# Performance work log

Measured on AMD Instinct MI355X. Metric: run time of the kernel, lower is better.

Reference implementation:

```python
import math
import jax
import jax.numpy as jnp
from jax import lax

D_MODEL = 1024
BATCH = 4
SEQ = 4096
DEPTH = 4
DEC_BATCH = 32
DEC_SEQ = 64
PAST_LEN = 2048

CHUNK = 64
Q_BLOCK = 128
H_A = 8
DN = 64
DR = 32
DV = 64
Q_RANK = 256
KV_RANK = 128
ROPE_THETA = 10000.0
MLA_SCALE = 1.0 / math.sqrt(DN + DR)
H_B = 8
N_B = 64
D_B = H_B * N_B
W_RANK = 64
A_RANK = 64
G_RANK = 128
D_MIX = H_A * DV + D_B
D_SHIFT = 3 * D_B + W_RANK + A_RANK + G_RANK
D_IN = Q_RANK + KV_RANK + DR + D_SHIFT
N_MEM = 256
MEM_HEADS = 4
MEM_HD = D_MODEL // MEM_HEADS
D_FF = 2816
EPS = 1e-6
GN_EPS = 64e-5
NEG_INF = -1e30


def rmsnorm(x, g):
    xf = x.astype(jnp.float32)
    y = xf * lax.rsqrt(jnp.mean(xf * xf, axis=-1, keepdims=True) + EPS)
    return (y * g.astype(jnp.float32)).astype(x.dtype)


def swiglu_half(x, g, w_gate, w_up, w_down):
    h = rmsnorm(x, g)
    return x + 0.5 * ((jax.nn.silu(h @ w_gate) * (h @ w_up)) @ w_down)


def rope(x, pos):
    half = DR // 2
    inv = ROPE_THETA ** (-jnp.arange(half, dtype=jnp.float32) / half)
    ang = pos.astype(jnp.float32)[:, None] * inv[None, :]
    shp = (1, pos.shape[0]) + (1,) * (x.ndim - 3) + (half,)
    cos = jnp.cos(ang).reshape(shp)
    sin = jnp.sin(ang).reshape(shp)
    xf = x.astype(jnp.float32)
    x1, x2 = xf[..., :half], xf[..., half:]
    return jnp.concatenate([x1 * cos - x2 * sin, x1 * sin + x2 * cos], axis=-1).astype(x.dtype)


def mla_block(q_lat, q_rope, q_pos, c_kv, k_rope, k_pos):
    s = (jnp.einsum('bqhc,bkc->bhqk', q_lat, c_kv)
         + jnp.einsum('bqhr,bkr->bhqk', q_rope, k_rope)).astype(jnp.float32) * MLA_SCALE
    limit = (q_pos // CHUNK + 1) * CHUNK
    mask = k_pos[None, :] < limit[:, None]
    s = jnp.where(mask[None, None], s, NEG_INF)
    p = jax.nn.softmax(s, axis=-1).astype(c_kv.dtype)
    return jnp.einsum('bhqk,bkc->bqhc', p, c_kv)


def wkv_scan(r, w, k, v, kk, a, s0):
    def step(S, inp):
        r_t, w_t, k_t, v_t, kk_t, a_t = inp
        sa = jnp.einsum('bhvk,bhk->bhv', S, -kk_t)
        S = (S * w_t[:, :, None, :] + sa[..., None] * (kk_t * a_t)[:, :, None, :]
             + v_t[..., None] * k_t[:, :, None, :])
        return S, jnp.einsum('bhvk,bhk->bhv', S, r_t)
    tm = lambda z: jnp.moveaxis(z, 1, 0)
    S, y = lax.scan(step, s0.astype(jnp.float32), (tm(r), tm(w), tm(k), tm(v), tm(kk), tm(a)))
    return S, jnp.moveaxis(y, 0, 1)


def token_mixer(h, pos, k_pos, ckv_past, krope_past, wkv0, shift0, lp):
    f32 = jnp.float32
    b, t, _ = h.shape
    proj = h @ lp['w_in']
    c_q, c_kv, k_r, p_b = jnp.split(proj, [Q_RANK, Q_RANK + KV_RANK, Q_RANK + KV_RANK + DR], axis=-1)
    q = (rmsnorm(c_q, lp['q_norm']) @ lp['w_uq']).reshape(b, t, H_A, DN + DR)
    q_rope = rope(q[..., DN:], pos)
    q_lat = jnp.einsum('bthd,hcd->bthc', q[..., :DN], lp['w_uk'])
    c_kv = rmsnorm(c_kv, lp['kv_norm'])
    k_r = rope(k_r, pos)
    if ckv_past is None:
        ckv_all, kr_all = c_kv, k_r
    else:
        ckv_all = jnp.concatenate([ckv_past, c_kv], axis=1)
        kr_all = jnp.concatenate([krope_past, k_r], axis=1)
    if t > Q_BLOCK:
        nb = t // Q_BLOCK
        to_blocks = lambda z: jnp.moveaxis(z.reshape((b, nb, Q_BLOCK) + z.shape[2:]), 1, 0)
        o = lax.map(lambda args: mla_block(args[0], args[1], args[2], ckv_all, kr_all, k_pos),
                    (to_blocks(q_lat), to_blocks(q_rope), pos.reshape(nb, Q_BLOCK)))
        o_lat = jnp.moveaxis(o, 0, 1).reshape(b, t, H_A, KV_RANK)
    else:
        o_lat = mla_block(q_lat, q_rope, pos, ckv_all, kr_all, k_pos)
    y_a = jnp.einsum('bthc,hcv->bthv', o_lat, lp['w_uv']).reshape(b, t, H_A * DV)
    prev = jnp.concatenate([shift0, p_b[:, :-1]], axis=1)
    xs = p_b + lp['shift_mu'] * (prev - p_b)
    r, k, v, xw, xa, xg = jnp.split(
        xs, [D_B, 2 * D_B, 3 * D_B, 3 * D_B + W_RANK, 3 * D_B + W_RANK + A_RANK], axis=-1)
    z = (lp['w0'] + jnp.tanh(xw) @ lp['w_up']).astype(f32)
    decay = jnp.exp(-jnp.exp(-jax.nn.softplus(-z) - 0.5))
    a = jax.nn.sigmoid((lp['a0'] + xa @ lp['a_up']).astype(f32))
    g = jax.nn.sigmoid(xg) @ lp['g_up']
    heads = lambda u: u.astype(f32).reshape(b, t, H_B, N_B)
    r_h, k_h, v_h, a_h, w_h = heads(r), heads(k), heads(v), heads(a), heads(decay)
    kk = k_h * lp['k_k'].astype(f32).reshape(H_B, N_B)
    kk = kk * lax.rsqrt(jnp.sum(kk * kk, axis=-1, keepdims=True) + 1e-12)
    k_h = k_h * (1.0 + (a_h - 1.0) * lp['k_a'].astype(f32).reshape(H_B, N_B))
    wkv, y = wkv_scan(r_h, w_h, k_h, v_h, kk, a_h, wkv0)
    mu = jnp.mean(y, axis=-1, keepdims=True)
    var = jnp.mean(jnp.square(y - mu), axis=-1, keepdims=True)
    y = ((y - mu) * lax.rsqrt(var + GN_EPS) * lp['gn_gain'].astype(f32).reshape(H_B, N_B)
         + lp['gn_bias'].astype(f32).reshape(H_B, N_B))
    y = y + jnp.sum(r_h * k_h * lp['r_k'].astype(f32), axis=-1, keepdims=True) * v_h
    y_b = y.reshape(b, t, D_B).astype(h.dtype) * g
    out = jnp.concatenate([y_a, y_b], axis=-1) @ lp['w_out']
    return out, c_kv, k_r, wkv.astype(wkv0.dtype), p_b[:, -1:]


def mem_kv(mem, lp):
    b = mem.shape[0]
    m = rmsnorm(mem, lp['mem_kv_norm'])
    mk = (m @ lp['w_mk']).reshape(b, N_MEM, MEM_HEADS, MEM_HD)
    mv = (m @ lp['w_mv']).reshape(b, N_MEM, MEM_HEADS, MEM_HD)
    return mk, mv


def mem_attend(x, mk, mv, lp):
    b, t, _ = x.shape
    h = rmsnorm(x, lp['xattn_norm'])
    q = (h @ lp['w_mq']).reshape(b, t, MEM_HEADS, MEM_HD)
    s = jnp.einsum('bqhd,bmhd->bhqm', q, mk).astype(jnp.float32) / math.sqrt(MEM_HD)
    p = jax.nn.softmax(s, axis=-1).astype(x.dtype)
    o = jnp.einsum('bhqm,bmhd->bqhd', p, mv).reshape(b, t, D_MODEL)
    return x + o @ lp['w_mo']


def layer(x, pos, k_pos, ckv_past, krope_past, wkv0, shift0, mk, mv, lp):
    x = swiglu_half(x, lp['ffn1_norm'], lp['ffn1_w_gate'], lp['ffn1_w_up'], lp['ffn1_w_down'])
    y, c_kv, k_r, wkv, shift = token_mixer(rmsnorm(x, lp['mix_norm']), pos, k_pos,
                                           ckv_past, krope_past, wkv0, shift0, lp)
    x = x + y
    x = mem_attend(x, mk, mv, lp)
    x = swiglu_half(x, lp['ffn2_norm'], lp['ffn2_w_gate'], lp['ffn2_w_up'], lp['ffn2_w_down'])
    return x, c_kv, k_r, wkv, shift


def setup_inputs(seed: int = 0) -> dict:
    key = jax.random.key(seed)
    keys = jax.random.split(key, 64)
    ctr = [0]

    def nrm(shape, scale):
        kk = keys[ctr[0]]
        ctr[0] += 1
        return scale * jax.random.normal(kk, shape, jnp.float32)

    def gain(shape):
        return 1.0 + nrm(shape, 0.05)

    L, D = DEPTH, D_MODEL
    return {
        'x_prompt': nrm((BATCH, SEQ, D), 1.0),
        'x_sample': nrm((DEC_BATCH, DEC_SEQ, D), 1.0),
        'mem_prompt': nrm((BATCH, N_MEM, D), 1.0),
        'cache_ckv': nrm((L, DEC_BATCH, PAST_LEN, KV_RANK), 1.0),
        'cache_krope': nrm((L, DEC_BATCH, PAST_LEN, DR), 1.0),
        'cache_mem_k': nrm((L, DEC_BATCH, N_MEM, MEM_HEADS, MEM_HD), 1.0),
        'cache_mem_v': nrm((L, DEC_BATCH, N_MEM, MEM_HEADS, MEM_HD), 1.0),
        'state_wkv': nrm((L, DEC_BATCH, H_B, N_B, N_B), 0.5),
        'state_shift': nrm((L, DEC_BATCH, 1, D_SHIFT), 1.0),
        'ffn1_norm': gain((L, D)),
        'ffn1_w_gate': nrm((L, D, D_FF), D ** -0.5),
        'ffn1_w_up': nrm((L, D, D_FF), D ** -0.5),
        'ffn1_w_down': nrm((L, D_FF, D), D_FF ** -0.5),
        'mix_norm': gain((L, D)),
        'w_in': nrm((L, D, D_IN), D ** -0.5),
        'q_norm': gain((L, Q_RANK)),
        'w_uq': nrm((L, Q_RANK, H_A * (DN + DR)), Q_RANK ** -0.5),
        'kv_norm': gain((L, KV_RANK)),
        'w_uk': nrm((L, H_A, KV_RANK, DN), KV_RANK ** -0.5),
        'w_uv': nrm((L, H_A, KV_RANK, DV), KV_RANK ** -0.5),
        'shift_mu': jax.nn.sigmoid(nrm((L, D_SHIFT), 1.0)),
        'w0': -2.0 + nrm((L, D_B), 0.5),
        'w_up': nrm((L, W_RANK, D_B), 0.5 * W_RANK ** -0.5),
        'a0': nrm((L, D_B), 0.5),
        'a_up': nrm((L, A_RANK, D_B), A_RANK ** -0.5),
        'g_up': nrm((L, G_RANK, D_B), G_RANK ** -0.5),
        'k_k': 0.85 + nrm((L, D_B), 0.05),
        'k_a': 1.0 + nrm((L, D_B), 0.05),
        'r_k': nrm((L, H_B, N_B), 0.1),
        'gn_gain': gain((L, D_B)),
        'gn_bias': nrm((L, D_B), 0.02),
        'w_out': nrm((L, D_MIX, D), D_MIX ** -0.5),
        'xattn_norm': gain((L, D)),
        'mem_kv_norm': gain((L, D)),
        'w_mq': nrm((L, D, D), D ** -0.5),
        'w_mk': nrm((L, D, D), D ** -0.5),
        'w_mv': nrm((L, D, D), D ** -0.5),
        'w_mo': nrm((L, D, D), D ** -0.5),
        'ffn2_norm': gain((L, D)),
        'ffn2_w_gate': nrm((L, D, D_FF), D ** -0.5),
        'ffn2_w_up': nrm((L, D, D_FF), D ** -0.5),
        'ffn2_w_down': nrm((L, D_FF, D), D_FF ** -0.5),
        'final_norm': gain((D,)),
    }


def reference(x_prompt, x_sample, mem_prompt, cache_ckv, cache_krope, cache_mem_k, cache_mem_v,
              state_wkv, state_shift, ffn1_norm, ffn1_w_gate, ffn1_w_up, ffn1_w_down, mix_norm, w_in,
              q_norm, w_uq, kv_norm, w_uk, w_uv, shift_mu, w0, w_up, a0, a_up, g_up, k_k, k_a, r_k,
              gn_gain, gn_bias, w_out, xattn_norm, mem_kv_norm, w_mq, w_mk, w_mv, w_mo,
              ffn2_norm, ffn2_w_gate, ffn2_w_up, ffn2_w_down, final_norm):
    b_p = x_prompt.shape[0]
    t_s = x_sample.shape[1]
    pos_p = jnp.arange(x_prompt.shape[1], dtype=jnp.int32)
    pos_s = PAST_LEN + jnp.arange(t_s, dtype=jnp.int32)
    kpos_s = jnp.arange(PAST_LEN + t_s, dtype=jnp.int32)
    wkv_zero = jnp.zeros((b_p, H_B, N_B, N_B), x_prompt.dtype)
    shift_zero = jnp.zeros((b_p, 1, D_SHIFT), x_prompt.dtype)
    xp, xs = x_prompt, x_sample
    ckv_p, kr_p, mk_p, mv_p, wkv_p, sh_p = [], [], [], [], [], []
    ckv_s, kr_s, wkv_s, sh_s = [], [], [], []
    for l in range(DEPTH):
        lp = {
            'ffn1_norm': ffn1_norm[l], 'ffn1_w_gate': ffn1_w_gate[l], 'ffn1_w_up': ffn1_w_up[l],
            'ffn1_w_down': ffn1_w_down[l], 'mix_norm': mix_norm[l], 'w_in': w_in[l],
            'q_norm': q_norm[l], 'w_uq': w_uq[l], 'kv_norm': kv_norm[l], 'w_uk': w_uk[l],
# ... rest of the reference not shown
```

## Files before the change

### kernel.hip

```cpp
#include <hip/hip_runtime.h>
#include <hip/hip_cooperative_groups.h>
#include <stdint.h>
#include <stdio.h>
namespace cg = cooperative_groups;

typedef unsigned short u16;
using bf16x8 = __attribute__((ext_vector_type(8))) short;
using f32x4 = __attribute__((ext_vector_type(4))) float;
using f32x16 = __attribute__((ext_vector_type(16))) float;

#ifndef REP_WHICH
#define REP_WHICH 0
#endif
#ifndef PROBE_REP
#define PROBE_REP 0
#endif
#ifndef PROBE_MASK
#define PROBE_MASK 0x3ff
#endif
#ifndef N_LAUNCH_PER_PHASE
#define N_LAUNCH_PER_PHASE 0
#endif

constexpr int TP = 16384, TS = 2048, T = TP + TS, NL = 4;
// ... 548 lines not shown
      s[2] = fma_s(sa, S##b.z, fma_s(s[2], S##w.z, mul_s(S##v, S##k.z))); \
      s[3] = fma_s(sa, S##b.w, fma_s(s[3], S##w.w, mul_s(S##v, S##k.w))); \
      float y = dpp_sum16(fma_s(s[1], S##r.y, mul_s(s[0], S##r.x)) + fma_s(s[3], S##r.w, mul_s(s[2], S##r.z))); \
      ykeep = (sub == ((st_) & 15)) ? y : ykeep; } while (0)
    float4 Ar, Aw, Ak, Aq, Ab, Br, Bw, Bk, Bq, Bb, Cr, Cw, Ck, Cq, Cb, Dr, Dw, Dk, Dq, Db;
    float Av, Bv, Cv, Dv, ykeep = 0.f;
    SC_LD(A, 0); SC_LD(B, 1); SC_LD(C, 2);
    for (int st = 0; st < 64; st += 4) {
      SC_LD(D, st + 3); SC_STEP(A, st);
      SC_LD(A, st + 4); SC_STEP(B, st + 1);
      SC_LD(B, st + 5); SC_STEP(C, st + 2);
      SC_LD(C, st + 6); SC_STEP(D, st + 3);
      if ((st & 15) == 12) YB[(size_t)(g0 + c0 + (st - 12) + sub) * 512 + il] = ykeep;
    }
  }
#undef SC_LD
#undef SC_STEP
#undef SC_GLOAD
#undef SC_GL1
#undef SC_ST1
  *(float4*)(Sout + i * 64 + j0) = make_float4(s[0], s[1], s[2], s[3]);
}

constexpr int LS = 68;
constexpr int LBUF = 64 * LS;
constexpr int LH = 72;

__device__ __forceinline__ void split8(const float* x, bf16x8& hi, bf16x8& lo) {
  union { bf16x8 v; unsigned u[4]; } H, Lo;
#pragma unroll
  for (int j = 0; j < 4; ++j) {
    const unsigned h = pack2(x[2 * j], x[2 * j + 1]);
    H.u[j] = h;
    Lo.u[j] = pack2(x[2 * j] - __uint_as_float(h << 16), x[2 * j + 1] - __uint_as_float(h & 0xffff0000u));
  }
  hi = H.v; lo = Lo.v;
}
template <int AM, int AK, int BKS, int BN, bool SPLIT = true>
__device__ __forceinline__ void mm64(const float* A, const float* B, f32x4 (&acc)[2], int m0, int n0, int lane) {
  const int lr = lane & 15, lq = lane >> 4;
#pragma unroll
  for (int ks = 0; ks < 2; ++ks) {
    const int k0 = ks * 32 + lq * 8;
    float a[8];
    if (AK == 1) {
      float4 x0 = *(const float4*)(A + (m0 + lr) * AM + k0), x1 = *(const float4*)(A + (m0 + lr) * AM + k0 + 4);
      a[0] = x0.x; a[1] = x0.y; a[2] = x0.z; a[3] = x0.w; a[4] = x1.x; a[5] = x1.y; a[6] = x1.z; a[7] = x1.w;
    } else {
#pragma unroll
      for (int j = 0; j < 8; ++j) a[j] = A[(m0 + lr) * AM + (k0 + j) * AK];
    }
    bf16x8 ah, al;
    if (SPLIT) split8(a, ah, al);
    else { union { bf16x8 v; unsigned u[4]; } H; for (int j = 0; j < 4; ++j) H.u[j] = pack2(a[2 * j], a[2 * j + 1]); ah = H.v; al = H.v; }
#pragma unroll
    for (int nt = 0; nt < 2; ++nt) {
      const int n = n0 + nt * 16 + lr;
      float b[8];
      if (BKS == 1) {
        float4 x0 = *(const float4*)(B + n * BN + k0), x1 = *(const float4*)(B + n * BN + k0 + 4);
        b[0] = x0.x; b[1] = x0.y; b[2] = x0.z; b[3] = x0.w; b[4] = x1.x; b[5] = x1.y; b[6] = x1.z; b[7] = x1.w;
      } else {
#pragma unroll
        for (int j = 0; j < 8; ++j) b[j] = B[(k0 + j) * BKS + n * BN];
      }
      if (SPLIT) {
        bf16x8 bh, bl; split8(b, bh, bl);
        acc[nt] = __builtin_amdgcn_mfma_f32_16x16x32_bf16(ah, bh, acc[nt], 0, 0, 0);
        acc[nt] = __builtin_amdgcn_mfma_f32_16x16x32_bf16(ah, bl, acc[nt], 0, 0, 0);
        acc[nt] = __builtin_amdgcn_mfma_f32_16x16x32_bf16(al, bh, acc[nt], 0, 0, 0);
      } else {
        union { bf16x8 v; unsigned u[4]; } Bh;
#pragma unroll
        for (int j = 0; j < 4; ++j) Bh.u[j] = pack2(b[2 * j], b[2 * j + 1]);
        acc[nt] = __builtin_amdgcn_mfma_f32_16x16x32_bf16(ah, Bh.v, acc[nt], 0, 0, 0);
      }
    }
  }
}
#define MM_ZERO(acc) do { acc[0] = f32x4{0.f, 0.f, 0.f, 0.f}; acc[1] = f32x4{0.f, 0.f, 0.f, 0.f}; } while (0)
#define MM_FOREACH(acc, BODY) do { _Pragma("unroll") for (int nt_ = 0; nt_ < 2; ++nt_) _Pragma("unroll") for (int rg_ = 0; rg_ < 4; ++rg_) { \
    const int m = m0 + lq * 4 + rg_, n = n0 + nt_ * 16 + lr; const float val = acc[nt_][rg_]; BODY } } while (0)

__device__ __forceinline__ void cprep_item(KPR p, int grow0, int h, int cid) {
  extern __shared__ __attribute__((aligned(16))) char smem[];
  float* B0 = (float*)smem; float* B1 = B0 + LBUF; float* B2 = B1 + LBUF; float* B3 = B2 + LBUF;
  float* B4 = B3 + LBUF; float* B5 = B4 + LBUF; float* B6 = B5 + LBUF; float* B7 = B6 + LBUF;
  float* wC = (float*)(smem + 139264);
  const int tid = tidx(), wid = tid >> 6, lane = tid & 63, lr = lane & 15, lq = lane >> 4;
  const int m0 = (wid >> 1) * 16, n0 = (wid & 1) * 32;
  const float* WB = (const float*)(p.ws + W_WB) + h * 64; const float* KKB = (const float*)(p.ws + W_KKB) + h * 64;
  const float* BB = (const float*)(p.ws + W_BB) + h * 64; const float* KB = (const float*)(p.ws + W_KB) + h * 64;
  const float* RB = (const float*)(p.ws + W_RB) + h * 64; const float* VB = (const float*)(p.ws + W_VB) + h * 64;
  f32x4 acc[2];
  __syncthreads();
#pragma unroll
  for (int q = 0; q < 2; ++q) {
    const int e = tid + q * NTHR, t = e >> 4, c4 = (e & 15) * 4;
    const size_t gi = (size_t)(grow0 + t) * 512 + c4;
    *(float4*)(B0 + t * LS + c4) = *(const float4*)(WB + gi);
    float4 kk = *(const float4*)(KKB + gi);
    *(float4*)(B1 + t * LS + c4) = make_float4(-kk.x, -kk.y, -kk.z, -kk.w);
    *(float4*)(B2 + t * LS + c4) = *(const float4*)(BB + gi);
    *(float4*)(B3 + t * LS + c4) = *(const float4*)(KB + gi);
    *(float4*)(B4 + t * LS + c4) = *(const float4*)(RB + gi);
  }
  __syncthreads();
  {
    const int j = tid & 63, sg = tid >> 6;
    float wv[8];
#pragma unroll
    for (int u = 0; u < 8; ++u) wv[u] = B0[(sg * 8 + u) * LS + j];
#pragma unroll
    for (int u = 1; u < 8; ++u) wv[u] *= wv[u - 1];
    float* segp = B5;
    segp[sg * 64 + j] = wv[7];
    __syncthreads();
    float pre = 1.f;
    for (int u = 0; u < sg; ++u) pre *= segp[u * 64 + j];
#pragma unroll
    for (int u = 0; u < 8; ++u) B0[(sg * 8 + u) * LS + j] = wv[u] * pre;
    if (sg == 7) wC[j] = wv[7] * pre;
  }
  __syncthreads();
  for (int e = tid; e < 4096; e += NTHR) {
    const int t = e >> 6, j = e & 63, o = t * LS + j;
    const float wt = B0[o], wp = t ? B0[o - LS] : 1.f, iw = 1.f / wt;
    B1[o] *= wp; B2[o] *= iw; B3[o] *= iw; B4[o] *= wt;
  }
  __syncthreads();
  MM_ZERO(acc); mm64<LS, 1, 1, LS>(B2, B1, acc, m0, n0, lane);
  MM_FOREACH(acc, { const float v = m < n ? val : 0.f; B5[m * LS + n] = v; B6[m * LS + n] = v + (m == n ? 1.f : 0.f); });
  __syncthreads();
  MM_ZERO(acc); mm64<LS, 1, LS, 1>(B5, B5, acc, m0, n0, lane);
  MM_FOREACH(acc, { B7[m * LS + n] = val; });
  __syncthreads();
  for (int it = 0; it < 5; ++it) {
    MM_ZERO(acc); mm64<LS, 1, LS, 1>(B6, B7, acc, m0, n0, lane);
    f32x4 acc2[2]; MM_ZERO(acc2);
    if (it < 4) mm64<LS, 1, LS, 1>(B7, B7, acc2, m0, n0, lane);
    __syncthreads();
    MM_FOREACH(acc, { B6[m * LS + n] += val; });
    if (it < 4) MM_FOREACH(acc2, { B7[m * LS + n] = val; });
    __syncthreads();
  }
  MM_ZERO(acc); mm64<1, LS, LS, 1>(B1, B6, acc, m0, n0, lane);
  MM_FOREACH(acc, { B5[m * LS + n] = val; });
  MM_ZERO(acc); mm64<LS, 1, 1, LS>(B3, B1, acc, m0, n0, lane);
  MM_FOREACH(acc, { B0[m * LS + n] = m < n ? val : 0.f; });
  __syncthreads();
  MM_ZERO(acc); mm64<LS, 1, LS, 1>(B0, B6, acc, m0, n0, lane);
  MM_FOREACH(acc, { B7[m * LS + n] = val; });
  __syncthreads();
  MM_ZERO(acc); mm64<LS, 1, 1, LS, false>(B2, B4, acc, m0, n0, lane);
  {
    f32x4 acc2[2]; MM_ZERO(acc2); mm64<LS, 1, 1, LS, false>(B3, B4, acc2, m0, n0, lane);
    __syncthreads();
    MM_FOREACH(acc, { B0[m * LS + n] = m <= n ? val : 0.f; });
    MM_FOREACH(acc2, { B1[m * LS + n] = m <= n ? val : 0.f; });
  }
  __syncthreads();
  {
    u16* RRT = (u16*)(p.ws + W_CRR) + (size_t)cid * 4096;
    MM_ZERO(acc); mm64<1, LS, 1, LS, false>(B0, B5, acc, m0, n0, lane);
    MM_FOREACH(acc, { RRT[m * 64 + n] = f2bf(val + B4[m * LS + n]); });
    MM_ZERO(acc); mm64<LS, 1, LS, 1, false>(B7, B0, acc, m0, n0, lane);
    MM_FOREACH(acc, { B6[m * LS + n] = val + B1[m * LS + n]; });
  }
  __syncthreads();
  for (int e = tid; e < 4096; e += NTHR) {
    const int t = e >> 6, j = e & 63, o = t * LS + j;
    const float wc = wC[j];
    B2[o] *= wc; B3[o] *= wc;
  }
#pragma unroll
  for (int q = 0; q < 2; ++q) {
    const int e = tid + q * NTHR, t = e >> 4, c4 = (e & 15) * 4;
    *(float4*)(B4 + t * LS + c4) = *(const float4*)(VB + (size_t)(grow0 + t) * 512 + c4);
  }
  __syncthreads();
  {
    float* YB = (float*)(p.ws + W_YB) + h * 64;
    MM_ZERO(acc); mm64<1, LS, LS, 1, false>(B6, B4, acc, m0, n0, lane);
    MM_FOREACH(acc, { YB[(size_t)(grow0 + m) * 512 + n] = val; });
    u16* PT = (u16*)(p.ws + W_CPT) + (size_t)cid * 4096;
    MM_ZERO(acc); mm64<1, LS, 1, LS, false>(B2, B5, acc, m0, n0, lane);
    MM_FOREACH(acc, { PT[m * 64 + n] = f2bf(val + (m == n ? wC[m] : 0.f)); });
    MM_ZERO(acc); mm64<LS, 1, LS, 1, false>(B7, B2, acc, m0, n0, lane);
    MM_FOREACH(acc, { B0[m * LS + n] = val + B3[m * LS + n]; });
  }
  __syncthreads();
  {
    float* CQ = (float*)(p.ws + W_CQ) + (size_t)cid * 4096;
    MM_ZERO(acc); mm64<1, LS, LS, 1, false>(B4, B0, acc, m0, n0, lane);
    MM_FOREACH(acc, { CQ[m * 64 + n] = val; });
  }
}

__device__ __forceinline__ void phase_cprep(KPR p) {
  for (int id = blockIdx.x; id < 2304; id += gridDim.x) {
    if (id < 2048) { int b = id >> 9, h = (id >> 6) & 7, c = id & 63; cprep_item(p, b * 4096 + c * 64, h, id); }
    else { int k = id - 2048; cprep_item(p, TP + (k >> 3) * 64, k & 7, id); }
  }
}

__device__ __forceinline__ void cseq_item(KPR p, int g0, int h, int nch, int cid0, const float* S0, float* Sout) {
  extern __shared__ __attribute__((aligned(16))) char smem[];
  float* Sf = (float*)smem;
  float* Qf = Sf + LBUF;
  float* Yf = Qf + LBUF;
  u16* Rb = (u16*)(Yf + LBUF);
  u16* Pb = Rb + 64 * LH;
  const int tid = tidx(), wid = tid >> 6, lane = tid & 63, lr = lane & 15, lq = lane >> 4;
  const int m0 = (wid >> 1) * 16, n0 = (wid & 1) * 32;
  float* YB = (float*)(p.ws + W_YB) + h * 64;
  const u16* RRT = (const u16*)(p.ws + W_CRR) + (size_t)cid0 * 4096;
  const u16* PT = (const u16*)(p.ws + W_CPT) + (size_t)cid0 * 4096;
  const float* CQ = (const float*)(p.ws + W_CQ) + (size_t)cid0 * 4096;
  __syncthreads();
  for (int e = tid; e < 4096; e += NTHR) { const int i = e >> 6, j = e & 63; Sf[i * LS + j] = S0 ? S0[e] : 0.f; }
  const int hr = tid >> 3, hc = (tid & 7) * 8;
  const int f0t = tid >> 4, f0c = (tid & 15) * 4;
  uint4 pr, pp; float4 q0, q1, y0, y1;
#define CS_LOAD(c_) do { \
    pr = *(const uint4*)(RRT + (size_t)(c_) * 4096 + hr * 64 + hc); pp = *(const uint4*)(PT + (size_t)(c_) * 4096 + hr * 64 + hc); \
    q0 = *(const float4*)(CQ + (size_t)(c_) * 4096 + f0t * 64 + f0c); q1 = *(const float4*)(CQ + (size_t)(c_) * 4096 + (f0t + 32) * 64 + f0c); \
    y0 = *(const float4*)(YB + (size_t)(g0 + (c_) * 64 + f0t) * 512 + f0c); y1 = *(const float4*)(YB + (size_t)(g0 + (c_) * 64 + f0t + 32) * 512 + f0c); } while (0)
  CS_LOAD(0);
  for (int c = 0; c < nch; ++c) {
    __syncthreads();
    *(uint4*)(Rb + hr * LH + hc) = pr; *(uint4*)(Pb + hr * LH + hc) = pp;
    *(float4*)(Qf + f0t * LS + f0c) = q0; *(float4*)(Qf + (f0t + 32) * LS + f0c) = q1;
    *(float4*)(Yf + f0t * LS + f0c) = y0; *(float4*)(Yf + (f0t + 32) * LS + f0c) = y1;
    __syncthreads();
    if (c + 1 < nch) CS_LOAD(c + 1);
    f32x4 ay[2], as[2]; MM_ZERO(ay); MM_ZERO(as);
#pragma unroll
    for (int ks = 0; ks < 2; ++ks) {
      const int k0 = ks * 32 + lq * 8;
      const bf16x8 ra = *(const bf16x8*)(Rb + (m0 + lr) * LH + k0);
      float sa[8];
      { float4 x0 = *(const float4*)(Sf + (m0 + lr) * LS + k0), x1 = *(const float4*)(Sf + (m0 + lr) * LS + k0 + 4);
        sa[0] = x0.x; sa[1] = x0.y; sa[2] = x0.z; sa[3] = x0.w; sa[4] = x1.x; sa[5] = x1.y; sa[6] = x1.z; sa[7] = x1.w; }
      bf16x8 sah, sal; split8(sa, sah, sal);
#pragma unroll
      for (int nt = 0; nt < 2; ++nt) {
        const int n = n0 + nt * 16 + lr;
        float sb[8];
        { float4 x0 = *(const float4*)(Sf + n * LS + k0), x1 = *(const float4*)(Sf + n * LS + k0 + 4);
          sb[0] = x0.x; sb[1] = x0.y; sb[2] = x0.z; sb[3] = x0.w; sb[4] = x1.x; sb[5] = x1.y; sb[6] = x1.z; sb[7] = x1.w; }
        bf16x8 sbh, sbl; split8(sb, sbh, sbl);
        ay[nt] = __builtin_amdgcn_mfma_f32_16x16x32_bf16(ra, sbh, ay[nt], 0, 0, 0);
        ay[nt] = __builtin_amdgcn_mfma_f32_16x16x32_bf16(ra, sbl, ay[nt], 0, 0, 0);
        const bf16x8 pb = *(const bf16x8*)(Pb + n * LH + k0);
        as[nt] = __builtin_amdgcn_mfma_f32_16x16x32_bf16(sah, pb, as[nt], 0, 0, 0);
        as[nt] = __builtin_amdgcn_mfma_f32_16x16x32_bf16(sal, pb, as[nt], 0, 0, 0);
      }
    }
    MM_FOREACH(ay, { YB[(size_t)(g0 + c * 64 + m) * 512 + n] = val + Yf[m * LS + n]; });
    __syncthreads();
    MM_FOREACH(as, { Sf[m * LS + n] = val + Qf[m * LS + n]; });
  }
#undef CS_LOAD
  __syncthreads();
  for (int e = tid; e < 4096; e += NTHR) { const int i = e >> 6, j = e & 63; Sout[e] = Sf[i * LS + j]; }
}

__device__ __forceinline__ void phase_yfin(KPR p, int l) {
  const int tid = tidx(), wid = tid >> 6, lane = tid & 63;
  const float* YB = (const float*)(p.ws + W_YB); const float* RB = (const float*)(p.ws + W_RB); const float* KB = (const float*)(p.ws + W_KB);
  const float* VB = (const float*)(p.ws + W_VB); const u16* GB = (const u16*)(p.ws + W_GB); u16* AO = (u16*)(p.ws + W_AO);
  const float* rk = p.in[I_RK] + l * 512; const float* gng = p.in[I_GNG] + l * 512; const float* gnb = p.in[I_GNB] + l * 512;
  for (int g = blockIdx.x * 8 + wid; g < T; g += gridDim.x * 8) {
#pragma unroll 2
    for (int h = 0; h < 8; ++h) {
      size_t i = (size_t)g * 512 + h * 64 + lane;
      float y = YB[i];
      float mu = wave_sum(y) * (1.f / 64.f);
      float dlt = y - mu;
      float var = wave_sum(dlt * dlt) * (1.f / 64.f);
      float bon = wave_sum(RB[i] * KB[i] * rk[h * 64 + lane]);
      float v = dlt * rsqrtf(var + 64e-5f) * gng[h * 64 + lane] + gnb[h * 64 + lane] + bon * VB[i];
      AO[(size_t)g * 1536 + 1024 + h * 64 + lane] = f2bf(v * bf2f(GB[i]));
    }
  }
// ... 265 lines not shown
    for (int idx = vb * NTHR + tid; idx < 32 * 4 * 256 * 32; idx += nvb * NTHR) {
      int d8 = idx & 31, m = (idx >> 5) & 255, h = (idx >> 13) & 3, b = idx >> 15;
      const float* s = cmk + ((size_t)(b * 256 + m) * 4 + h) * 256 + d8 * 8;
      float4 a = *(const float4*)s, c = *(const float4*)(s + 4);
      uint4 o; o.x = pack2(a.x, a.y); o.y = pack2(a.z, a.w); o.z = pack2(c.x, c.y); o.w = pack2(c.z, c.w);
      *(uint4*)(MKS + (size_t)idx * 8) = o;
    }
    tconv_v(MVTS, 256, 32768, 256, vb, nvb, [=](int k, int n) { return cmv[((size_t)((n >> 10) * 256 + k) * 4 + ((n >> 8) & 3)) * 256 + (n & 255)]; });
  }
}

__device__ __forceinline__ void mla_sub(KPR p, int b, int c, int half) {
  const u16* QB = (const u16*)(p.ws + W_QB); u16* AO = (u16*)(p.ws + W_AO);
  size_t tok = (size_t)b * 4096 + c * 64 + half * 32;
  attn_item<160, 128, 8>(QB + tok * 1280, 160, 256, (const u16*)(p.ws + W_KP) + (size_t)b * 4096 * 160, 160,
                         (const u16*)(p.ws + W_VTP) + (size_t)b * 128 * 4096, 4096, (c + 1) * 64, AO + tok * 1536, 1536);
}
__device__ __forceinline__ void phase_mix(KPR p, int l, int mode = 0) {
  extern __shared__ __attribute__((aligned(16))) char smem[];
  int* sItem = (int*)(smem + SMEM_ITEM);
  int* cnt = (int*)(p.ws + W_CNT) + l + mode * 8;
  for (;;) {
    __syncthreads();
    if (threadIdx.x == 0) *sItem = atomicAdd(cnt, 1);
    __syncthreads();
    int it = *sItem;
    if (it >= 864) break;
    if (mode == 2 && (it < 32 || it >= 608)) continue;
    if (it < 32) {
      int b = it >> 3, h = it & 7;
      cseq_item(p, b * 4096, h, 64, (b * 8 + h) * 64, nullptr, p.out + OO_WKVP + ((size_t)(l * 4 + b) * 8 + h) * 4096);
    } else if (it < 608) {
      int k = it - 32;
      if (k >= 248 && k < 312) {
        int j = k - 248; int b = j >> 1, half = j & 1;
        const u16* QB = (const u16*)(p.ws + W_QB); u16* AO = (u16*)(p.ws + W_AO);
        size_t tok = (size_t)TP + b * 64 + half * 32;
        attn_item<160, 128, 8>(QB + tok * 1280, 160, 256, (const u16*)(p.ws + W_KS) + (size_t)b * 2112 * 160, 160,
                               (const u16*)(p.ws + W_VTS) + (size_t)b * 128 * 2112, 2112, 2112, AO + tok * 1536, 1536);
      } else {
        if (k >= 312) k -= 64;
        int c = 63 - (k >> 3), b = (k >> 1) & 3, half = k & 1;
        mla_sub(p, b, c, half);
      }
    } else {
      int k = it - 608; int b = k >> 3, h = k & 7;
      cseq_item(p, TP + b * 64, h, 1, 2048 + k, p.in[I_SWKV] + ((size_t)(l * 32 + b) * 8 + h) * 4096,
                p.out + OO_WKVS + ((size_t)(l * 32 + b) * 8 + h) * 4096);
    }
  }
}

__device__ __forceinline__ void xattn_item(KPR p, int l, int it) {
  const u16* QX = (const u16*)(p.ws + W_QX); u16* XO = (u16*)(p.ws + W_XO);
  if (it < 256) {
    int b = it >> 6, h = (it >> 4) & 3, qt = it & 15;
    size_t tok = (size_t)b * 4096 + qt * 256;
    for (int hv = 0; hv < 2; ++hv)
      attn_item<256, 128, 1>(QX + tok * 1024 + h * 256, 1024, 256, (const u16*)(p.ws + W_MKP) + (size_t)((l * 4 + b) * 4 + h) * 65536, 256,
                             (const u16*)(p.ws + W_MVTP) + (size_t)((l * 4 + b) * 4 + h) * 65536 + hv * 128 * 256, 256, 256, XO + tok * 1024 + h * 256 + hv * 128, 1024);
  } else {
    int k = it - 256; int b = k >> 2, h = k & 3;
    size_t tok = (size_t)TP + b * 64;
    for (int hv = 0; hv < 2; ++hv)
      attn_item<256, 128, 1>(QX + tok * 1024 + h * 256, 1024, 64, (const u16*)(p.ws + W_MKS) + (size_t)(b * 4 + h) * 65536, 256,
                             (const u16*)(p.ws + W_MVTS) + (size_t)(b * 4 + h) * 65536 + hv * 128 * 256, 256, 256, XO + tok * 1024 + h * 256 + hv * 128, 1024);
  }
}

constexpr int CH_NST = 10;
__device__ __forceinline__ void phase_chain(KPR p, int ci, int dup = 0) {
  extern __shared__ __attribute__((aligned(16))) char smem[];
  int* sItem = (int*)(smem + SMEM_ITEM);
  int* CT = (int*)(p.ws + W_CNT) + dup * 8192;
  const float rc = dup ? 0.f : 1.f;
  int* q = CT + 3800 + ci; int* xa = CT + 72 + ci; int* oa = CT + 80 + ci;
  int* cnt = CT + 128 + ci * CH_NST * 72;
  int* stamp = CT + 4096 + ci * CH_NST * 72;
  int* G = CT + 8000 + ci; int* xast = CT + 8010 + ci; int* oast = CT + 8020 + ci;
  int lastG = 0;
  const bool hasTail = ci >= 1, hasHead = ci < NL;
  const int lt = ci - 1, lh = ci;
  const int e0 = hasTail ? 288 : 0, e1 = e0 + (hasTail ? 288 : 0), e2 = e1 + (hasTail ? 384 : 0), e3 = e2 + (hasTail ? 288 : 0),
            e4 = e3 + (hasTail ? 1584 : 0), e5 = e4 + (hasTail ? 288 : 0), e6 = e5 + (hasHead ? 1584 : 0), e7 = e6 + (hasHead ? 288 : 0),
            e8 = e7 + (hasHead ? 224 : 0), e9 = e8 + (hasHead ? 648 : 0);
  float* X = (float*)(p.ws + W_X); u16* XB = (u16*)(p.ws + W_XB); float* SSQ = (float*)(p.ws + W_SSQ); u16* ACT = (u16*)(p.ws + W_ACT);
  const int grp = blockIdx.x & 7;
  int nxt = 0;
  if (tidx() == 0) nxt = atomicAdd(q + grp * 8, 1) * 8 + grp;
  for (;;) {
    const int tid = tidx();
    if (tid == 0) {
      const int it = nxt;
      if (it < e9) {
        int st, idx;
        if (it < e0) { st = 0; idx = it; } else if (it < e1) { st = 1; idx = it - e0; } else if (it < e2) { st = 2; idx = it - e1; }
        else if (it < e3) { st = 3; idx = it - e2; } else if (it < e4) { st = 4; idx = it - e3; } else if (it < e5) { st = 5; idx = it - e4; }
        else if (it < e6) { st = 6; idx = it - e5; } else if (it < e7) { st = 7; idx = it - e6; } else if (it < e8) { st = 8; idx = it - e7; }
        else { st = 9; idx = it - e8; }
        int pm = 0, pn = 0;
        if (st == 2) pm = idx < 256 ? ((idx >> 6) * 16 + (idx & 15)) : (64 + ((idx - 256) >> 4));
        else if (st != 8) tile_map(idx, 72, (st == 4 || st == 6) ? 22 : (st == 9 ? 9 : 4), pm, pn);
        const int* c1 = nullptr; const int* c2 = nullptr;
        switch (st) {
          case 1: c1 = stamp + 0 * 72 + pm; break;
          case 2: c1 = stamp + 1 * 72 + pm; break;
          case 3: c1 = stamp + 2 * 72 + pm; break;
          case 4: c1 = stamp + 3 * 72 + pm; c2 = xast; break;
          case 5: c1 = stamp + 4 * 72 + pm; break;
          case 6: if (hasTail) c1 = stamp + 5 * 72 + pm; break;
          case 7: c1 = stamp + 6 * 72 + pm; break;
          case 8: if (hasTail) c1 = xast; break;
          case 9: c1 = stamp + 7 * 72 + pm; if (hasTail) c2 = oast; break;
          default: break;
        }
        if (dup) { c1 = nullptr; c2 = nullptr; }
        int s1 = 0, s2 = 0;
        if (c1) while ((s1 = __hip_atomic_load(c1, __ATOMIC_RELAXED, __HIP_MEMORY_SCOPE_AGENT)) == 0) __builtin_amdgcn_s_sleep(4);
        if (c2) while ((s2 = __hip_atomic_load(c2, __ATOMIC_RELAXED, __HIP_MEMORY_SCOPE_AGENT)) == 0) __builtin_amdgcn_s_sleep(4);
        if ((s1 > s2 ? s1 : s2) >= lastG) {
          const int g = __hip_atomic_load(G, __ATOMIC_RELAXED, __HIP_MEMORY_SCOPE_AGENT);
          __builtin_amdgcn_fence(__ATOMIC_ACQUIRE, "agent");
          asm volatile("s_waitcnt vmcnt(0)" ::: "memory");
          lastG = g;
        }
        sItem[1] = st; sItem[2] = idx; sItem[3] = pm; sItem[4] = pn;
      }
      sItem[0] = it;
    }
    __syncthreads();
    if (sItem[0] >= e9) break;
    const int st = sItem[1], idx = sItem[2], pm = sItem[3], pn = sItem[4];
    if (tid == 0) nxt = atomicAdd(q + grp * 8, 1) * 8 + grp;
    if (dup && !((PROBE_MASK >> st) & 1)) { __syncthreads(); continue; }
    const u16* WTt = (const u16*)(p.ws + W_WT) + (size_t)(lt < 0 ? 0 : lt) * WE_LAYER;
    const u16* WTh = (const u16*)(p.ws + W_WT) + (size_t)(lh >= NL ? 0 : lh) * WE_LAYER;
    switch (st) {
      case 0: gemm_tile((const u16*)(p.ws + W_AO), WTt + WE_OUT, 1536, pm, pn, EpiRes{X, XB, SSQ, rc}); break;
      case 1: gemm_tile(XB, WTt + WE_MQ, 1024, pm, pn, EpiScaleBf{SSQ, (u16*)(p.ws + W_QX), 1024}); break;
      case 2: xattn_item(p, lt, idx); break;
      case 3: gemm_tile((const u16*)(p.ws + W_XO), WTt + WE_MO, 1024, pm, pn, EpiRes{X, XB, SSQ, rc}); break;
      case 4: gemm_tile(XB, WTt + WE_GU2, 1024, pm, pn, EpiGU{SSQ, ACT}); break;
      case 5: gemm_tile(ACT, WTt + WE_D2, DFF, pm, pn, EpiRes{X, XB, SSQ, 0.5f * rc}); break;
      case 6: gemm_tile(XB, WTh + WE_GU1, 1024, pm, pn, EpiGU{SSQ, ACT}); break;
      case 7: gemm_tile(ACT, WTh + WE_D1, DFF, pm, pn, EpiRes{X, XB, SSQ, 0.5f * rc}); break;
      case 8: conv_caches(p, lh, idx, 224); break;
      default: gemm_tile(XB, WTh + WE_IN, 1024, pm, pn, EpiScaleBf{SSQ, (u16*)(p.ws + W_PROJ), DINP}); break;
    }
    asm volatile("s_waitcnt vmcnt(0)" ::: "memory");
    __syncthreads();
    if (tidx() == 64) {
      __builtin_amdgcn_fence(__ATOMIC_RELEASE, "agent");
      asm volatile("s_waitcnt vmcnt(0)" ::: "memory");
      atomicAdd(G, 1);
      const int full = (st == 4 || st == 6) ? 22 : (st == 9 ? 9 : (st == 2 ? (pm < 64 ? 4 : 16) : 4));
      if (atomicAdd(cnt + st * 72 + pm, 1) + 1 == full)
        __hip_atomic_store(stamp + st * 72 + pm, __hip_atomic_load(G, __ATOMIC_RELAXED, __HIP_MEMORY_SCOPE_AGENT), __ATOMIC_RELAXED, __HIP_MEMORY_SCOPE_AGENT);
      if (st == 2 && atomicAdd(xa, 1) + 1 == 384)
        __hip_atomic_store(xast, __hip_atomic_load(G, __ATOMIC_RELAXED, __HIP_MEMORY_SCOPE_AGENT), __ATOMIC_RELAXED, __HIP_MEMORY_SCOPE_AGENT);
      if (st == 0 && atomicAdd(oa, 1) + 1 == 288)
        __hip_atomic_store(oast, __hip_atomic_load(G, __ATOMIC_RELAXED, __HIP_MEMORY_SCOPE_AGENT), __ATOMIC_RELAXED, __HIP_MEMORY_SCOPE_AGENT);
    }
  }
}

__device__ __forceinline__ void phase_final(KPR p) {
  const int tid = tidx(), wid = tid >> 6, lane = tid & 63;
  const float* X = (const float*)(p.ws + W_X); const float* fn = p.in[I_FN];
  for (int g = blockIdx.x * 8 + wid; g < T; g += gridDim.x * 8) {
    float4 v[4]; float ss = 0.f;
#pragma unroll
    for (int i = 0; i < 4; ++i) { v[i] = *(const float4*)(X + (size_t)g * 1024 + i * 256 + lane * 4); ss += v[i].x * v[i].x + v[i].y * v[i].y + v[i].z * v[i].z + v[i].w * v[i].w; }
    ss = wave_sum(ss);
    float rs = rsqrtf(ss * (1.f / 1024.f) + 1e-6f);
#pragma unroll
    for (int i = 0; i < 4; ++i) {
      float4 gn = *(const float4*)(fn + i * 256 + lane * 4);
      *(float4*)(p.out + OO_Y + (size_t)g * 1024 + i * 256 + lane * 4) = make_float4(v[i].x * rs * gn.x, v[i].y * rs * gn.y, v[i].z * rs * gn.z, v[i].w * rs * gn.w);
    }
  }
}

constexpr int NPL = 6;
constexpr int N_PHASES = 3 + NPL * NL + 1;

__device__ __forceinline__ void run_phase(KPR p, int ph) {
  if (ph == 0) { phase_init(p); return; }
  if (ph == 1) {
    for (int l = 0; l < NL; ++l) {
      const u16* WT = (const u16*)(p.ws + W_WT) + (size_t)l * WE_LAYER;
      gemm_phase((const u16*)(p.ws + W_MB), WT + WE_MK, 1024, 4, 4, (2 * l) * 16,
                 EpiMem<false>{p.out + OO_MKP + (size_t)l * 1048576, (u16*)(p.ws + W_MKP) + (size_t)l * 16 * 65536});
      gemm_phase((const u16*)(p.ws + W_MB), WT + WE_MV, 1024, 4, 4, (2 * l + 1) * 16,
                 EpiMem<true>{p.out + OO_MVP + (size_t)l * 1048576, (u16*)(p.ws + W_MVTP) + (size_t)l * 16 * 65536});
    }
    return;
  }
  if (ph == 2) { phase_chain(p, 0); if (PROBE_REP & 1) { cg::this_grid().sync(); phase_chain(p, 0, 1); } return; }
  if (ph == N_PHASES - 1) { if (PROBE_REP & 64) for (int i = 0; i < 40; ++i) cg::this_grid().sync(); phase_final(p); return; }
  const int l = (ph - 3) / NPL, s = (ph - 3) % NPL;
  const u16* WT = (const u16*)(p.ws + W_WT) + (size_t)l * WE_LAYER;
  switch (s) {
    case 0: phase_prep(p, l); if (PROBE_REP & 2) { cg::this_grid().sync(); phase_prep(p, l); } break;
    case 1:
      gemm_phase((const u16*)(p.ws + W_CQB), WT + WE_Q, 256, 72, 5, 0, EpiQ{(u16*)(p.ws + W_QB), (const float2*)(p.ws + W_ROPE)});
      gemm_phase((const u16*)(p.ws + W_A2), WT + WE_RW, 256, 72, 6, 360,
                 EpiRW{p.in[I_W0] + l * 512, p.in[I_A0] + l * 512, p.in[I_KA] + l * 512, p.ws});
      break;
    case 2: phase_cprep(p); if (PROBE_REP & 8) { cg::this_grid().sync(); phase_cprep(p); } break;
    case 3: phase_mix(p, l, 0); if (PROBE_REP & 16) { cg::this_grid().sync(); phase_mix(p, l, 2); } break;
    case 4: phase_yfin(p, l); if (PROBE_REP & 32) { cg::this_grid().sync(); phase_yfin(p, l); } break;
    default: phase_chain(p, l + 1); if (PROBE_REP & 1) { cg::this_grid().sync(); phase_chain(p, l + 1, 1); } break;
  }
}

__device__ __forceinline__ void grid_barrier(int* CT, int gen) {
  asm volatile("s_waitcnt vmcnt(0)" ::: "memory");
  __syncthreads();
  if (tidx() == 0) {
    __builtin_amdgcn_fence(__ATOMIC_RELEASE, "agent");
    asm volatile("s_waitcnt vmcnt(0)" ::: "memory");
    int* grpc = CT + 15000 + (blockIdx.x & 7) * 32;
    int* glob = CT + 15000 + 8 * 32;
    const int per = gridDim.x >> 3;
    if (atomicAdd(grpc, 1) + 1 == per * (gen + 1)) atomicAdd(glob, 1);
    while (__hip_atomic_load(glob, __ATOMIC_RELAXED, __HIP_MEMORY_SCOPE_AGENT) < 8 * (gen + 1)) __builtin_amdgcn_s_sleep(1);
    __builtin_amdgcn_fence(__ATOMIC_ACQUIRE, "agent");
    asm volatile("s_waitcnt vmcnt(0)" ::: "memory");
  }
  __syncthreads();
}

__global__ void __launch_bounds__(NTHR) mega(Params p) {
  cg::grid_group grid = cg::this_grid();
  for (int ph = p.ph_lo; ph < p.ph_hi; ++ph) {
    const __attribute__((address_space(4))) Params* q = (const __attribute__((address_space(4))) Params*)__builtin_amdgcn_kernarg_segment_ptr();
    asm volatile("" : "+s"(q));
    run_phase(*q, ph);
// ... 44 lines not shown
```

Measured before the change: 9.493 ms.

## Prefetch next cprep chunk into registers and coarsen gate-up GEMM work items

The chunk-prep phase now loads the next work item's six input tiles (w, kk, b, k, r, v) into registers while the current item computes, so global-load latency overlaps the MFMA work. The v tile is also taken from registers instead of being reloaded later. Separately, each gate/up FFN work item in the chained phase now computes two adjacent N tiles, which halves the item count and the per-item completion counters from 22 to 11. The gains come from hidden load latency and less scheduling and atomic overhead, at the cost of higher register pressure and coarser load balance.

Measured after the change: 9.219 ms. -2.9%, faster.

```diff
diff --git a/kernel.hip b/kernel.hip
--- a/kernel.hip
+++ b/kernel.hip
@@ -654,7 +654,18 @@
 #define MM_FOREACH(acc, BODY) do { _Pragma("unroll") for (int nt_ = 0; nt_ < 2; ++nt_) _Pragma("unroll") for (int rg_ = 0; rg_ < 4; ++rg_) { \
     const int m = m0 + lq * 4 + rg_, n = n0 + nt_ * 16 + lr; const float val = acc[nt_][rg_]; BODY } } while (0)
 
-__device__ __forceinline__ void cprep_item(KPR p, int grow0, int h, int cid) {
+#define CPRE_PARAMS float4& c_w0, float4& c_w1, float4& c_q0, float4& c_q1, float4& c_b0, float4& c_b1, float4& c_k0, float4& c_k1, float4& c_r0, float4& c_r1, float4& c_v0, float4& c_v1
+#define CPRE_ARGS(P) P##w0, P##w1, P##q0, P##q1, P##b0, P##b1, P##k0, P##k1, P##r0, P##r1, P##v0, P##v1
+__device__ __forceinline__ void cprep_load(KPR p, int grow0, int h, int tid, CPRE_PARAMS) {
+  const int t0 = tid >> 4, c4 = (tid & 15) * 4;
+  const size_t g0 = (size_t)(grow0 + t0) * 512 + h * 64 + c4, g1 = g0 + (size_t)32 * 512;
+  const float* WB = (const float*)(p.ws + W_WB); const float* KKB = (const float*)(p.ws + W_KKB); const float* BB = (const float*)(p.ws + W_BB);
+  const float* KB = (const float*)(p.ws + W_KB); const float* RB = (const float*)(p.ws + W_RB); const float* VB = (const float*)(p.ws + W_VB);
+  c_w0 = *(const float4*)(WB + g0); c_w1 = *(const float4*)(WB + g1); c_q0 = *(const float4*)(KKB + g0); c_q1 = *(const float4*)(KKB + g1);
+  c_b0 = *(const float4*)(BB + g0); c_b1 = *(const float4*)(BB + g1); c_k0 = *(const float4*)(KB + g0); c_k1 = *(const float4*)(KB + g1);
+  c_r0 = *(const float4*)(RB + g0); c_r1 = *(const float4*)(RB + g1); c_v0 = *(const float4*)(VB + g0); c_v1 = *(const float4*)(VB + g1);
+}
+__device__ __forceinline__ void cprep_item(KPR p, int grow0, int h, int cid, int ngrow0, int nh, CPRE_PARAMS) {
   extern __shared__ __attribute__((aligned(16))) char smem[];
   float* B0 = (float*)smem; float* B1 = B0 + LBUF; float* B2 = B1 + LBUF; float* B3 = B2 + LBUF;
   float* B4 = B3 + LBUF; float* B5 = B4 + LBUF; float* B6 = B5 + LBUF; float* B7 = B6 + LBUF;
@@ -666,18 +677,17 @@
   const float* RB = (const float*)(p.ws + W_RB) + h * 64; const float* VB = (const float*)(p.ws + W_VB) + h * 64;
   f32x4 acc[2];
   __syncthreads();
-#pragma unroll
-  for (int q = 0; q < 2; ++q) {
-    const int e = tid + q * NTHR, t = e >> 4, c4 = (e & 15) * 4;
-    const size_t gi = (size_t)(grow0 + t) * 512 + c4;
-    *(float4*)(B0 + t * LS + c4) = *(const float4*)(WB + gi);
-    float4 kk = *(const float4*)(KKB + gi);
-    *(float4*)(B1 + t * LS + c4) = make_float4(-kk.x, -kk.y, -kk.z, -kk.w);
-    *(float4*)(B2 + t * LS + c4) = *(const float4*)(BB + gi);
-    *(float4*)(B3 + t * LS + c4) = *(const float4*)(KB + gi);
-    *(float4*)(B4 + t * LS + c4) = *(const float4*)(RB + gi);
-  }
-  __syncthreads();
+  {
+    const int t0 = tid >> 4, c4 = (tid & 15) * 4, o0 = t0 * LS + c4, o1 = (t0 + 32) * LS + c4;
+    *(float4*)(B0 + o0) = c_w0; *(float4*)(B0 + o1) = c_w1;
+    *(float4*)(B1 + o0) = make_float4(-c_q0.x, -c_q0.y, -c_q0.z, -c_q0.w); *(float4*)(B1 + o1) = make_float4(-c_q1.x, -c_q1.y, -c_q1.z, -c_q1.w);
+    *(float4*)(B2 + o0) = c_b0; *(float4*)(B2 + o1) = c_b1;
+    *(float4*)(B3 + o0) = c_k0; *(float4*)(B3 + o1) = c_k1;
+    *(float4*)(B4 + o0) = c_r0; *(float4*)(B4 + o1) = c_r1;
+  }
+  const float4 vk0 = c_v0, vk1 = c_v1;
+  __syncthreads();
+  cprep_load(p, ngrow0, nh, tid, CPRE_ARGS(c_));
   {
     const int j = tid & 63, sg = tid >> 6;
     float wv[8];
@@ -745,11 +755,7 @@
     const float wc = wC[j];
     B2[o] *= wc; B3[o] *= wc;
   }
-#pragma unroll
-  for (int q = 0; q < 2; ++q) {
-    const int e = tid + q * NTHR, t = e >> 4, c4 = (e & 15) * 4;
-    *(float4*)(B4 + t * LS + c4) = *(const float4*)(VB + (size_t)(grow0 + t) * 512 + c4);
-  }
+  { const int t0 = tid >> 4, c4 = (tid & 15) * 4; *(float4*)(B4 + t0 * LS + c4) = vk0; *(float4*)(B4 + (t0 + 32) * LS + c4) = vk1; }
   __syncthreads();
   {
     float* YB = (float*)(p.ws + W_YB) + h * 64;
@@ -769,10 +775,20 @@
   }
 }
 
+__device__ __forceinline__ void cprep_decode(int id, int& grow0, int& h) {
+  if (id < 2048) { grow0 = (id >> 9) * 4096 + (id & 63) * 64; h = (id >> 6) & 7; }
+  else { const int k = id - 2048; grow0 = TP + (k >> 3) * 64; h = k & 7; }
+}
 __device__ __forceinline__ void phase_cprep(KPR p) {
-  for (int id = blockIdx.x; id < 2304; id += gridDim.x) {
-    if (id < 2048) { int b = id >> 9, h = (id >> 6) & 7, c = id & 63; cprep_item(p, b * 4096 + c * 64, h, id); }
-    else { int k = id - 2048; cprep_item(p, TP + (k >> 3) * 64, k & 7, id); }
+  float4 u_w0, u_w1, u_q0, u_q1, u_b0, u_b1, u_k0, u_k1, u_r0, u_r1, u_v0, u_v1;
+  int id = blockIdx.x, grow0 = 0, h = 0;
+  cprep_decode(id < 2304 ? id : 0, grow0, h); cprep_load(p, grow0, h, tidx(), CPRE_ARGS(u_));
+  for (; id < 2304; id += gridDim.x) {
+    const int nid = id + gridDim.x;
+    int ng = 0, nh = 0;
+    cprep_decode(nid < 2304 ? nid : id, ng, nh);
+    cprep_item(p, grow0, h, id, ng, nh, CPRE_ARGS(u_));
+    grow0 = ng; h = nh;
   }
 }
 
@@ -1204,7 +1220,7 @@
   const bool hasTail = ci >= 1, hasHead = ci < NL;
   const int lt = ci - 1, lh = ci;
   const int e0 = hasTail ? 288 : 0, e1 = e0 + (hasTail ? 288 : 0), e2 = e1 + (hasTail ? 384 : 0), e3 = e2 + (hasTail ? 288 : 0),
-            e4 = e3 + (hasTail ? 1584 : 0), e5 = e4 + (hasTail ? 288 : 0), e6 = e5 + (hasHead ? 1584 : 0), e7 = e6 + (hasHead ? 288 : 0),
+            e4 = e3 + (hasTail ? 792 : 0), e5 = e4 + (hasTail ? 288 : 0), e6 = e5 + (hasHead ? 792 : 0), e7 = e6 + (hasHead ? 288 : 0),
             e8 = e7 + (hasHead ? 224 : 0), e9 = e8 + (hasHead ? 648 : 0);
   float* X = (float*)(p.ws + W_X); u16* XB = (u16*)(p.ws + W_XB); float* SSQ = (float*)(p.ws + W_SSQ); u16* ACT = (u16*)(p.ws + W_ACT);
   const int grp = blockIdx.x & 7;
@@ -1222,7 +1238,7 @@
         else { st = 9; idx = it - e8; }
         int pm = 0, pn = 0;
         if (st == 2) pm = idx < 256 ? ((idx >> 6) * 16 + (idx & 15)) : (64 + ((idx - 256) >> 4));
-        else if (st != 8) tile_map(idx, 72, (st == 4 || st == 6) ? 22 : (st == 9 ? 9 : 4), pm, pn);
+        else if (st != 8) tile_map(idx, 72, (st == 4 || st == 6) ? 11 : (st == 9 ? 9 : 4), pm, pn);
         const int* c1 = nullptr; const int* c2 = nullptr;
         switch (st) {
           case 1: c1 = stamp + 0 * 72 + pm; break;
@@ -1262,9 +1278,9 @@
       case 1: gemm_tile(XB, WTt + WE_MQ, 1024, pm, pn, EpiScaleBf{SSQ, (u16*)(p.ws + W_QX), 1024}); break;
       case 2: xattn_item(p, lt, idx); break;
       case 3: gemm_tile((const u16*)(p.ws + W_XO), WTt + WE_MO, 1024, pm, pn, EpiRes{X, XB, SSQ, rc}); break;
-      case 4: gemm_tile(XB, WTt + WE_GU2, 1024, pm, pn, EpiGU{SSQ, ACT}); break;
+      case 4: gemm_tile(XB, WTt + WE_GU2, 1024, pm, 2 * pn, EpiGU{SSQ, ACT}); gemm_tile(XB, WTt + WE_GU2, 1024, pm, 2 * pn + 1, EpiGU{SSQ, ACT}); break;
       case 5: gemm_tile(ACT, WTt + WE_D2, DFF, pm, pn, EpiRes{X, XB, SSQ, 0.5f * rc}); break;
-      case 6: gemm_tile(XB, WTh + WE_GU1, 1024, pm, pn, EpiGU{SSQ, ACT}); break;
+      case 6: gemm_tile(XB, WTh + WE_GU1, 1024, pm, 2 * pn, EpiGU{SSQ, ACT}); gemm_tile(XB, WTh + WE_GU1, 1024, pm, 2 * pn + 1, EpiGU{SSQ, ACT}); break;
       case 7: gemm_tile(ACT, WTh + WE_D1, DFF, pm, pn, EpiRes{X, XB, SSQ, 0.5f * rc}); break;
       case 8: conv_caches(p, lh, idx, 224); break;
       default: gemm_tile(XB, WTh + WE_IN, 1024, pm, pn, EpiScaleBf{SSQ, (u16*)(p.ws + W_PROJ), DINP}); break;
@@ -1275,7 +1291,7 @@
       __builtin_amdgcn_fence(__ATOMIC_RELEASE, "agent");
       asm volatile("s_waitcnt vmcnt(0)" ::: "memory");
       atomicAdd(G, 1);
-      const int full = (st == 4 || st == 6) ? 22 : (st == 9 ? 9 : (st == 2 ? (pm < 64 ? 4 : 16) : 4));
+      const int full = (st == 4 || st == 6) ? 11 : (st == 9 ? 9 : (st == 2 ? (pm < 64 ? 4 : 16) : 4));
       if (atomicAdd(cnt + st * 72 + pm, 1) + 1 == full)
         __hip_atomic_store(stamp + st * 72 + pm, __hip_atomic_load(G, __ATOMIC_RELAXED, __HIP_MEMORY_SCOPE_AGENT), __ATOMIC_RELAXED, __HIP_MEMORY_SCOPE_AGENT);
       if (st == 2 && atomicAdd(xa, 1) + 1 == 384)
```
